# Kernel tuning notes

Hardware: AMD Instinct MI355X
Metric: run time of the kernel (lower is better)

Reference implementation:

```python
import math
import jax
import jax.numpy as jnp
from jax import lax

D_MODEL = 1024
BATCH = 16
SEQ = 2048
DEPTH = 2
DEC_BATCH = 8
DEC_SEQ = 64
PAST_LEN = 4096

CHUNK = 64
EPS = 1e-6
N_BRANCH = 4
D_BR = 512
D_A = 512
G_A = 4
CH_A = D_A // G_A
MLP_CHUNK = 128
D_B = 512
S5_GROUP = 16
G_B = D_B // S5_GROUP
P_B = 64
H_C = 4
DK_C = 64
DV_C = 128
D_C = H_C * DV_C
GATE_RANK = 16
GATE_TAU = 16.0
H_D = 4
DH_D = 64
D_D = H_D * 2 * DH_D
Q_BLOCK = 128
D_FF = 2816
CONV_W = 3
IN_SPLITS = (D_A, D_A, D_B, H_C * DK_C, H_C * DK_C, D_C, GATE_RANK, D_C,
             H_D * 2 * DH_D, H_D * 2 * DH_D, D_D, N_BRANCH * D_MODEL)
N_IN = sum(IN_SPLITS)


def rms_norm(x, g):
    xf = x.astype(jnp.float32)
    y = xf * lax.rsqrt(jnp.mean(xf * xf, axis=-1, keepdims=True) + EPS)
    return (y * g.astype(jnp.float32)).astype(x.dtype)


def split_in(proj):
    pts, acc = [], 0
    for s in IN_SPLITS[:-1]:
        acc += s
        pts.append(acc)
    return jnp.split(proj, pts, axis=-1)


def gmlp_mix(a_u, a_v, v_g, ws, bs):
    B, T, _ = a_u.shape
    u = jax.nn.gelu(a_u)
    v = rms_norm(jax.nn.gelu(a_v), v_g)
    L = min(MLP_CHUNK, T)
    n = T // L
    causal = jnp.tril(jnp.ones((L, L), dtype=bool))
    w = jnp.where(causal, ws[:, :L, :L], 0)
    vg = v.reshape(B, n, L, G_A, CH_A)
    mixed = jnp.einsum('gts,bnsgc->bntgc', w, vg) + jnp.transpose(bs[:, :L])[None, None, :, :, None]
    return u * mixed.reshape(B, T, D_A), v


def _complex_affine_combine(e1, e2):
    a1r, a1i, b1r, b1i = e1
    a2r, a2i, b2r, b2i = e2
    return (a1r * a2r - a1i * a2i, a1r * a2i + a1i * a2r,
            a2r * b1r - a2i * b1i + b2r, a2r * b1i + a2i * b1r + b2i)


def s5_mix(x, h0_re, h0_im, lam_re, lam_im, log_dt, b_re, b_im, c_re, c_im, d_skip, w_glu, b_glu):
    B, T, _ = x.shape
    f32 = jnp.float32
    xf = x.astype(f32)
    lr, li = lam_re.astype(f32), lam_im.astype(f32)
    dt = jnp.exp(log_dt.astype(f32))[:, None]
    mag = jnp.exp(lr * dt)
    ar, ai = mag * jnp.cos(li * dt), mag * jnp.sin(li * dt)
    den = lr * lr + li * li
    nr, ni = ar - 1.0, ai
    kr, ki = (nr * lr + ni * li) / den, (ni * lr - nr * li) / den
    br_, bi_ = b_re.astype(f32), b_im.astype(f32)
    bbar_re = kr[..., None] * br_ - ki[..., None] * bi_
    bbar_im = kr[..., None] * bi_ + ki[..., None] * br_
    xg = xf.reshape(B, T, G_B, S5_GROUP)
    bu_re = jnp.einsum('gpc,btgc->tbgp', bbar_re, xg)
    bu_im = jnp.einsum('gpc,btgc->tbgp', bbar_im, xg)
    a_re = jnp.broadcast_to(ar[None, None], (T, 1, G_B, P_B))
    a_im = jnp.broadcast_to(ai[None, None], (T, 1, G_B, P_B))
    ca_re, ca_im, s_re, s_im = lax.associative_scan(_complex_affine_combine, (a_re, a_im, bu_re, bu_im), axis=0)
    h0r, h0i = h0_re.astype(f32)[None], h0_im.astype(f32)[None]
    h_re = s_re + ca_re * h0r - ca_im * h0i
    h_im = s_im + ca_re * h0i + ca_im * h0r
    y = (jnp.einsum('gcp,tbgp->btgc', c_re.astype(f32), h_re)
         - jnp.einsum('gcp,tbgp->btgc', c_im.astype(f32), h_im))
    y = y.reshape(B, T, D_B) + d_skip.astype(f32) * xf
    z = jax.nn.gelu(y)
    out = z * jax.nn.sigmoid(z @ w_glu.astype(f32) + b_glu.astype(f32))
    return out.astype(x.dtype), h_re[-1], h_im[-1]


def gla_mix(q, k, v, log_a, S0):
    B, T = q.shape[:2]
    L = min(CHUNK, T)
    n = T // L

    def to_chunks(t):
        return t.reshape(B, n, L, H_C, t.shape[-1]).transpose(1, 0, 3, 2, 4)

    causal = jnp.tril(jnp.ones((L, L), dtype=bool))

    def step(S, inp):
        qc, kc, vc, gc = inp
        b = jnp.cumsum(gc, axis=2)
        qe = qc * jnp.exp(b)
        ke = kc * jnp.exp(-b)
        att = jnp.where(causal, jnp.einsum('bhid,bhjd->bhij', qe, ke), 0.0)
        o = jnp.einsum('bhij,bhjv->bhiv', att, vc) + jnp.einsum('bhid,bhdv->bhiv', qe, S)
        bl = b[:, :, -1:, :]
        S_new = (jnp.exp(bl[:, :, 0, :])[..., None] * S
                 + jnp.einsum('bhjd,bhjv->bhdv', kc * jnp.exp(bl - b), vc))
        return S_new, o

    S_fin, o = lax.scan(step, S0, (to_chunks(q), to_chunks(k), to_chunks(v), to_chunks(log_a)))
    return o.transpose(1, 0, 3, 2, 4).reshape(B, T, H_C, DV_C), S_fin


def diff_core(q, k, v, lam, mask):
    s = jnp.einsum('bqhcd,bkhcd->bhcqk', q, k) * (DH_D ** -0.5)
    if mask is not None:
        s = jnp.where(mask, s, -jnp.inf)
    p = jax.nn.softmax(s, axis=-1)
    att = p[:, :, 0] - lam * p[:, :, 1]
    return jnp.einsum('bhqk,bkhv->bqhv', att, v)


def diff_attn_prompt(q, k, v, lam):
    B, T = q.shape[:2]
    nb = T // Q_BLOCK
    qb = q.reshape(B, nb, Q_BLOCK, H_D, 2, DH_D).transpose(1, 0, 2, 3, 4, 5)
    kchunk = jnp.arange(T) // CHUNK

    def one(args):
        qblk, i = args
        qchunk = (i * Q_BLOCK + jnp.arange(Q_BLOCK)) // CHUNK
        mask = kchunk[None, :] <= qchunk[:, None]
        return diff_core(qblk, k, v, lam, mask)

    o = lax.map(one, (qb, jnp.arange(nb)))
    return o.transpose(1, 0, 2, 3, 4).reshape(B, T, H_D, 2 * DH_D)


def conv_ffn(x, prev, w_up, conv_w, conv_b, w_down):
    T = x.shape[1]
    up = x @ w_up
    hp = jnp.concatenate([prev.astype(up.dtype), up], axis=1)
    c = conv_b + sum(conv_w[j] * hp[:, j:j + T] for j in range(CONV_W))
    gate, val = jnp.split(c, 2, axis=-1)
    return (jax.nn.silu(gate) * val) @ w_down, hp[:, T:]


def trunk_layer(x, pl, layer_idx, st, prompt):
    B, T, _ = x.shape
    f32 = jnp.float32
    h = rms_norm(x, pl['norm1_g'])
    (a_u, a_v, s5_in, c_q, c_k, c_v, c_code, c_r,
     d_q, d_k, d_v, gate_logits) = split_in(h @ pl['w_in'])
    ya, v_rows = gmlp_mix(a_u, a_v, pl['gmlp_v_g'], pl['gmlp_ws'], pl['gmlp_bs'])
    yb, ssm_re, ssm_im = s5_mix(s5_in, st['ssm_re'], st['ssm_im'], pl['s5_lam_re'], pl['s5_lam_im'],
                                pl['s5_log_dt'], pl['s5_b_re'], pl['s5_b_im'], pl['s5_c_re'], pl['s5_c_im'],
                                pl['s5_d'], pl['s5_w_glu'], pl['s5_b_glu'])
    qg = c_q.astype(f32).reshape(B, T, H_C, DK_C) * (DK_C ** -0.5)
    kg = c_k.astype(f32).reshape(B, T, H_C, DK_C)
    vg = c_v.astype(f32).reshape(B, T, H_C, DV_C)
    log_a = jax.nn.log_sigmoid((c_code @ pl['gla_w_alpha'] + pl['gla_b_alpha']).astype(f32)) / GATE_TAU
    og, gla_S = gla_mix(qg, kg, vg, log_a.reshape(B, T, H_C, DK_C), st['gla'].astype(f32))
    yc = (rms_norm(og, pl['gla_norm_g']) * jax.nn.silu(c_r.astype(f32).reshape(B, T, H_C, DV_C)))
    yc = yc.reshape(B, T, D_C).astype(x.dtype)
    lam_init = 0.8 - 0.6 * math.exp(-0.3 * layer_idx)
    dl = pl['diff_lambda'].astype(f32)
    lam = jnp.exp(jnp.sum(dl[0] * dl[1])) - jnp.exp(jnp.sum(dl[2] * dl[3])) + lam_init
    dq = rms_norm(d_q.astype(f32).reshape(B, T, H_D, 2, DH_D), pl['diff_qnorm_g'])
    dk = rms_norm(d_k.astype(f32).reshape(B, T, H_D, 2, DH_D), pl['diff_knorm_g'])
    dv = d_v.astype(f32).reshape(B, T, H_D, 2 * DH_D)
    if prompt:
        od = diff_attn_prompt(dq, dk, dv, lam)
    else:
        k_all = jnp.concatenate([st['k'].astype(f32), dk], axis=1)
        v_all = jnp.concatenate([st['v'].astype(f32), dv], axis=1)
        od = diff_core(dq, k_all, v_all, lam, None)
    yd = (rms_norm(od, pl['diff_subln_g']) * (1.0 - lam_init)).reshape(B, T, D_D).astype(x.dtype)
    gl = (gate_logits + pl['b_gate']).reshape(B, T, N_BRANCH, D_MODEL)
    ys = (ya, yb, yc, yd)
    merged = sum(jax.nn.sigmoid(gl[:, :, b]) * (ys[b] @ pl['w_branch'][b]) for b in range(N_BRANCH))
    x = x + merged @ pl['w_out']
    f, conv_rows = conv_ffn(rms_norm(x, pl['norm2_g']), st['ffn_conv'], pl['ffn_w_up'],
                            pl['ffn_conv_w'], pl['ffn_conv_b'], pl['ffn_w_down'])
    x = x + f
    new = dict(diff_k=dk.astype(x.dtype), diff_v=dv.astype(x.dtype), ssm_re=ssm_re.astype(x.dtype),
               ssm_im=ssm_im.astype(x.dtype), gla=gla_S.astype(x.dtype), ffn_conv=conv_rows,
               gmlp_v=v_rows)
    return x, new


def setup_inputs(seed: int = 0) -> dict:
    key = jax.random.key(seed)
    ks = iter(jax.random.split(key, 64))
    f32 = jnp.float32

    def nrm(shape, scale=1.0):
        return scale * jax.random.normal(next(ks), shape, f32)

    def gain(shape):
        return 1.0 + nrm(shape, 0.02)

    return {
        'x_prompt': nrm((BATCH, SEQ, D_MODEL)),
        'x_sample': nrm((DEC_BATCH, DEC_SEQ, D_MODEL)),
        'cache_diff_k': nrm((DEPTH, DEC_BATCH, PAST_LEN, H_D, 2, DH_D)),
        'cache_diff_v': nrm((DEPTH, DEC_BATCH, PAST_LEN, H_D, 2 * DH_D)),
        'state_ssm_re': nrm((DEPTH, DEC_BATCH, G_B, P_B), 0.1),
        'state_ssm_im': nrm((DEPTH, DEC_BATCH, G_B, P_B), 0.1),
        'state_gla': nrm((DEPTH, DEC_BATCH, H_C, DK_C, DV_C), 0.3),
        'state_ffn_conv': nrm((DEPTH, DEC_BATCH, CONV_W - 1, 2 * D_FF)),
        'norm1_g': gain((DEPTH, D_MODEL)),
        'w_in': nrm((DEPTH, D_MODEL, N_IN), D_MODEL ** -0.5),
        'b_gate': nrm((DEPTH, N_BRANCH * D_MODEL), 0.1),
        'gmlp_v_g': gain((DEPTH, D_A)),
        'gmlp_ws': nrm((DEPTH, G_A, MLP_CHUNK, MLP_CHUNK), 0.5 * MLP_CHUNK ** -0.5),
        'gmlp_bs': 1.0 + nrm((DEPTH, G_A, MLP_CHUNK), 0.1),
        's5_lam_re': -0.5 + nrm((DEPTH, G_B, P_B), 0.01),
        's5_lam_im': jnp.pi * jnp.arange(P_B, dtype=f32) + nrm((DEPTH, G_B, P_B), 0.01),
        's5_log_dt': jax.random.uniform(next(ks), (DEPTH, G_B), f32, math.log(1e-3), math.log(1e-1)),
        's5_b_re': nrm((DEPTH, G_B, P_B, S5_GROUP), (2 * S5_GROUP) ** -0.5),
        's5_b_im': nrm((DEPTH, G_B, P_B, S5_GROUP), (2 * S5_GROUP) ** -0.5),
        's5_c_re': nrm((DEPTH, G_B, S5_GROUP, P_B), P_B ** -0.5),
        's5_c_im': nrm((DEPTH, G_B, S5_GROUP, P_B), P_B ** -0.5),
        's5_d': nrm((DEPTH, D_B)),
# ... rest of the reference not shown
```

## Files before the change

kernel.hip:

```cpp
#include <hip/hip_runtime.h>
#include <hip/hip_cooperative_groups.h>
#include <cstdio>
namespace cg = cooperative_groups;

#define LAS __attribute__((address_space(3)))
#define DEV __device__ __forceinline__
typedef unsigned short u16;
typedef short bf16x8 __attribute__((ext_vector_type(8)));
typedef float f32x4 __attribute__((ext_vector_type(4)));
typedef float f32x2 __attribute__((ext_vector_type(2)));
typedef unsigned u32x4 __attribute__((ext_vector_type(4)));
typedef unsigned u32x2 __attribute__((ext_vector_type(2)));

constexpr int MTP = 32768, MT = 33280;
constexpr int NINP = 8960;
constexpr int NMIX = 19;
constexpr int GATE0 = 4864;
constexpr float EPS = 1e-6f;
constexpr float LOG2E = 1.4426950408889634f;

constexpr size_t O_Y = 0, O_DKP = 34078720, O_DVP = 67633152, O_SREP = 101187584, O_SIMP = 101253120, O_GLAP = 101318656,
                 O_FCP = 102367232, O_DKS = 102727680, O_DVS = 103251968, O_SRES = 103776256, O_SIMS = 103809024, O_GLAS = 103841792,
                 O_FCS = 104366080, O_GMV = 104546304;

constexpr size_t SZ_H = (size_t)MT * 1024 * 2;
constexpr size_t SZ_HALF = (size_t)MT * 512 * 2;
constexpr size_t W_H = 0;
constexpr size_t W_P1 = W_H + SZ_H;
constexpr size_t W_P2 = W_P1 + SZ_H;
constexpr size_t W_S5 = W_P2 + SZ_H;
constexpr size_t W_GVT = W_S5 + SZ_HALF;
constexpr size_t W_CQ = W_GVT + SZ_HALF;
constexpr size_t W_CK = W_CQ + SZ_HALF / 2;
constexpr size_t W_CVT = W_CK + SZ_HALF / 2;
constexpr size_t W_CODE = W_CVT + SZ_HALF;
constexpr size_t W_DKP = W_CODE + (size_t)MT * 16 * 4;
constexpr size_t W_DKS = W_DKP + (size_t)MTP * 512 * 2;
constexpr size_t W_DVTP = W_DKS + (size_t)8 * 4160 * 512 * 2;
constexpr size_t W_DVTS = W_DVTP + (size_t)MTP * 512 * 2;
constexpr size_t W_ROWSQ = W_DVTS + (size_t)8 * 4160 * 512 * 2;
constexpr size_t W_MISC = W_ROWSQ + (size_t)MT * 4;
constexpr size_t W_WIN = W_MISC + 4096;
constexpr size_t W_WBR = W_WIN + (size_t)NINP * 1024 * 2;
constexpr size_t W_WOUT = W_WBR + (size_t)2 * 1024 * 1024 * 2;
constexpr size_t W_WGLU = W_WOUT + (size_t)1024 * 1024 * 2;
constexpr size_t W_WUP = W_WGLU + (size_t)512 * 512 * 2;
constexpr size_t W_WDN = W_WUP + (size_t)5632 * 1024 * 2;
constexpr size_t W_MFS = W_WDN + (size_t)1024 * 2816 * 2;
constexpr size_t W_BAR = W_MFS + (size_t)512 * 1024 * 4;
constexpr size_t W_END = W_BAR + 16384;
constexpr size_t W_MERGED = W_CQ;
constexpr size_t W_SCR = W_DKP;
constexpr size_t W_ACT = W_P1;
constexpr size_t W_HEAD = W_DVTP;
constexpr size_t W_TAIL = W_HEAD + (size_t)520 * 2 * 5632 * 4;
static_assert(W_TAIL + (size_t)520 * 2 * 5632 * 4 <= W_ROWSQ, "head/tail alias");
static_assert((size_t)MT * 2816 * 2 <= W_CQ - W_P1, "act alias");

struct Params { const float* in[38]; float* out; unsigned char* ws; };
typedef const __attribute__((address_space(4))) Params CP;

DEV int tid_o() { int t = threadIdx.x; asm volatile("" : "+v"(t)); return t; }
DEV int bid_o() { int t = blockIdx.x; asm volatile("" : "+s"(t)); return t; }
DEV float bf2f(u16 v) { return __uint_as_float(((unsigned)v) << 16); }
typedef __bf16 b16x2 __attribute__((ext_vector_type(2)));
DEV unsigned pk2(float lo, float hi) { const f32x2 v = {lo, hi}; const b16x2 r = __builtin_convertvector(v, b16x2); return __builtin_bit_cast(unsigned, r); }
DEV u16 f2bf(float v) { return (u16)(pk2(v, 0.f) & 0xffffu); }
DEV float fsigmoid(float x) { return __builtin_amdgcn_rcpf(1.f + __expf(-x)); }
DEV float fsilu(float x) { return x * fsigmoid(x); }
DEV float fgelu(float x) { return x * fsigmoid(1.5957691216057308f * (x + 0.044715f * x * x * x)); }
DEV float flogsig(float x) { return fminf(x, 0.f) - __logf(1.f + __expf(-fabsf(x))); }
DEV f32x4 mfma16(bf16x8 a, bf16x8 b, f32x4 c) { return __builtin_amdgcn_mfma_f32_16x16x32_bf16(a, b, c, 0, 0, 0); }
DEV u32x2 pk4(f32x4 v) { u32x2 r; r.x = pk2(v[0], v[1]); r.y = pk2(v[2], v[3]); return r; }
DEV float red_fq(float v) { v += __shfl_xor(v, 16); v += __shfl_xor(v, 32); return v; }
DEV float wave_sum(float v) { for (int o = 32; o; o >>= 1) v += __shfl_xor(v, o); return v; }

namespace pg8 {
constexpr int BM = 256, BK = 64, HALF = 128, HTB = HALF * BK * 2, NXCD = 8, WGM = 8;
DEV int lds_byte(int r, int c) { const int st = (r >> 4) * 2 + (c >> 5), rr = r & 15, cc = c & 31, ob = rr * 64 + cc * 2; return st * 1024 + (ob ^ (((ob >> 9) & 1) << 5)); }
DEV void stage_rc(int b, int& R, int& C) { const int st = b / 1024, sb = b % 1024, swz = sb ^ (((sb >> 9) & 1) << 5); R = (st >> 1) * 16 + swz / 64; C = (st & 1) * 32 + (swz % 64) / 2; }
struct GUnit { const char* A; const char* B; int nt, pm, pn, kind; };
struct TileOrder {
    int nM, nN, nwg, G, c;
    DEV void init(int nM_, int nN_, int G_, int c_) { nM = nM_; nN = nN_; nwg = nM * nN; G = G_; c = c_; }
    DEV bool tile(int i, int& pm, int& pn) const {
        const long L = (long)i * G + c; if (L >= nwg) return false;
        int wgid = (int)L; { const int q = nwg / NXCD, r = nwg % NXCD, xcd = wgid % NXCD, off = wgid / NXCD; wgid = (xcd < r ? xcd * (q + 1) : r * (q + 1) + (xcd - r) * q) + off; }
        const int nig = WGM * nN, gid = wgid / nig, fm = gid * WGM, gsz = (nM - fm) < WGM ? (nM - fm) : WGM;
        pm = fm + ((wgid % nig) % gsz); pn = (wgid % nig) / gsz; return true;
    }
};
struct TailSched {
    TileOrder T; const char* A; const char* B; int ld, nt, npiece, ntp;
    DEV bool next(int i, GUnit& u) const { int pm, pn;
        if (T.tile(i, pm, pn)) { u.pm = pm; u.pn = pn; u.kind = 0; u.nt = nt; u.A = A + (size_t)pm * 256 * ld * 2; u.B = B + (size_t)pn * 256 * ld * 2; return true; }
        const int i0 = (T.nwg - T.c + T.G - 1) / T.G; const int j = (i - i0) * T.G + T.c; if (j >= 8 * npiece) return false;
        const int tile = j / npiece, kp = j % npiece; pm = 128 + (tile >> 2); pn = tile & 3; u.pm = pm; u.pn = pn; u.kind = 1; u.nt = ntp;
        u.A = A + (size_t)pm * 256 * ld * 2 + (size_t)kp * ntp * 128; u.B = B + (size_t)pn * 256 * ld * 2 + (size_t)kp * ntp * 128; return true; }
};
struct PlainSched {
    TileOrder T; const char* A; const char* B; int ld, nt;
    DEV bool next(int i, GUnit& u) const { int pm, pn; if (!T.tile(i, pm, pn)) return false; u.pm = pm; u.pn = pn; u.kind = 0; u.nt = nt;
        u.A = A + (size_t)pm * 256 * ld * 2; u.B = B + (size_t)pn * 256 * ld * 2; return true; }
// ... 155 lines not shown
                    if (smp) { const int rs_ = row - MTP; o = out + O_DKS + (size_t)l * 262144 + (size_t)rs_ * 512; kb = (u16*)(ws + W_DKS) + ((size_t)(rs_ >> 6) * 4160 + 4096 + (rs_ & 63)) * 512; }
                    else { o = out + O_DKP + (size_t)l * 16777216 + (size_t)row * 512; kb = (u16*)(ws + W_DKP) + (size_t)row * 512; }
                    FOR_BN { const f32x4 v = acc[ai][bj][m][n] * rs * gv[bj][n]; const int d = hh * 64 + 32 * bj + 16 * n + 4 * fq;
                        *(f32x4*)(o + d) = v; *(u32x2*)(kb + d) = pk4(v); } } }
        } else {
            if (wc == 0) { float* C = (float*)(ws + W_CODE);
                FOR_AM { const int row = rowb + ai * 128 + m * 16; *(f32x4*)(C + (size_t)row * 16 + 4 * fq) = acc[ai][0][m][0]; } }
        }
    }
};

struct EpiGlu {
    unsigned char* ws; const float* bias;
    DEV void operator()(const AccT& acc, const GUnit& u, int wr, int wc, int fr, int fq) const {
        const u16* Z = (const u16*)(ws + W_S5); u16* P1 = (u16*)(ws + W_P1);
        const int rowb = u.pm * 256 + wr * 64 + fr, cb = u.pn * 256 + wc * 32 + 4 * fq;
        FOR_AM { const int row = rowb + ai * 128 + m * 16; FOR_BN { const int col = cb + bj * 128 + n * 16;
            const f32x4 bv = *(const f32x4*)(bias + col); const u32x2 zz = *(const u32x2*)(Z + (size_t)row * 512 + col);
            f32x4 z; z[0] = __uint_as_float(zz.x << 16); z[1] = __uint_as_float(zz.x & 0xffff0000u); z[2] = __uint_as_float(zz.y << 16); z[3] = __uint_as_float(zz.y & 0xffff0000u);
            f32x4 v = acc[ai][bj][m][n] + bv;
            for (int e = 0; e < 4; ++e) v[e] = z[e] * fsigmoid(v[e]);
            *(u32x2*)(P1 + (size_t)row * 1024 + 512 + col) = pk4(v); } }
    }
};

struct MergeSched {
    pg8::TileOrder T; unsigned char* ws;
    DEV void fill(GUnit& u, int pm, int pn, int b, int sub) const {
        u.pm = pm; u.pn = pn;
        if (sub) { u.nt = 16; u.A = (const char*)ws + W_H + (size_t)pm * 256 * 2048; u.B = (const char*)ws + W_WIN + (size_t)(GATE0 + b * 1024 + pn * 256) * 2048; }
        else { u.nt = 8; u.A = (const char*)ws + (b < 2 ? W_P1 : W_P2) + (size_t)pm * 256 * 2048 + (b & 1) * 1024;
               u.B = (const char*)ws + W_WBR + (size_t)(b >> 1) * 1024 * 2048 + (size_t)pn * 256 * 2048 + (b & 1) * 1024; }
    }
    DEV bool next(int i, GUnit& u) const {
        int pm, pn;
        if (T.tile(i >> 3, pm, pn)) { const int s = i & 7; u.kind = s; fill(u, pm, pn, s >> 1, s & 1); return true; }
        const int i0 = (T.nwg - T.c + T.G - 1) / T.G; const int jj = i - 8 * i0; const int job = (jj >> 1) * T.G + T.c; if (job >= 32) return false;
        const int tile = job >> 2, b = job & 3; u.kind = 8 + 2 * b + (jj & 1); fill(u, 128 + (tile >> 2), tile & 3, b, jj & 1); return true;
    }
};
struct EpiMerge {
    unsigned char* ws; const float* bgate;
    DEV void operator()(const AccT& acc, const GUnit& u, int wr, int wc, int fr, int fq) const {
        u32x4* sT = (u32x4*)(ws + W_SCR) + (size_t)bid_o() * 16 * 512 + tid_o();
        u32x4* sS = (u32x4*)(ws + W_SCR + (size_t)32 * 1024 * 1024) + (size_t)bid_o() * 16 * 512 + tid_o();
        const int s = u.kind & 7, b = s >> 1; const bool smp = u.kind >= 8;
        if (!(s & 1)) {
#pragma unroll
            for (int q = 0; q < 16; ++q) { const int ai = q >> 3, bj = (q >> 2) & 1, m = q & 3; const u32x2 lo = pk4(acc[ai][bj][m][0]), hi = pk4(acc[ai][bj][m][1]);
                u32x4 w; w.x = lo.x; w.y = lo.y; w.z = hi.x; w.w = hi.y; sT[q * 512] = w; }
        } else {
            u16* MG = (u16*)(ws + W_MERGED);
            const int rowb = u.pm * 256 + wr * 64 + fr, cb = u.pn * 256 + wc * 32 + 4 * fq;
            const bool ldS = b > 0 && !smp;
            u32x4 twq[3], swq[3];
#pragma unroll
            for (int q = 0; q < 2; ++q) { twq[q] = sT[q * 512]; swq[q] = (u32x4){0u, 0u, 0u, 0u}; if (ldS) swq[q] = sS[q * 512]; }
#pragma unroll
            for (int q = 0; q < 16; ++q) { const int ai = q >> 3, bj = (q >> 2) & 1, m = q & 3; __builtin_amdgcn_sched_barrier(0);
                if (q + 2 < 16) { twq[(q + 2) % 3] = sT[(q + 2) * 512]; swq[(q + 2) % 3] = (u32x4){0u, 0u, 0u, 0u}; if (ldS) swq[(q + 2) % 3] = sS[(q + 2) * 512]; }
                const u32x4 tw = twq[q % 3], sw = swq[q % 3];
                const unsigned tws[4] = {tw.x, tw.y, tw.z, tw.w}; const unsigned sws[4] = {sw.x, sw.y, sw.z, sw.w};
                f32x4 r[2];
#pragma unroll
                for (int n = 0; n < 2; ++n) { const int col = cb + bj * 128 + n * 16; const f32x4 bv = *(const f32x4*)(bgate + b * 1024 + col);
                    f32x4 v = acc[ai][bj][m][n] + bv;
#pragma unroll
                    for (int e = 0; e < 4; ++e) { const unsigned tt = tws[n * 2 + (e >> 1)], st = sws[n * 2 + (e >> 1)];
                        const float tv = (e & 1) ? __uint_as_float(tt & 0xffff0000u) : __uint_as_float(tt << 16);
                        const float sv = (e & 1) ? __uint_as_float(st & 0xffff0000u) : __uint_as_float(st << 16);
                        v[e] = fsigmoid(v[e]) * tv + sv; }
                    r[n] = v; }
                if (smp) { float* mf = (float*)(ws + W_MFS) + (size_t)(rowb + ai * 128 + m * 16 - MTP) * 1024 + cb + bj * 128;
#pragma unroll
                    for (int n = 0; n < 2; ++n)
#pragma unroll
                        for (int e = 0; e < 4; ++e) atomicAdd(mf + n * 16 + e, r[n][e]); }
                else if (b < 3) { const u32x2 lo = pk4(r[0]), hi = pk4(r[1]); u32x4 w; w.x = lo.x; w.y = lo.y; w.z = hi.x; w.w = hi.y; sS[q * 512] = w; }
                else { const int row = rowb + ai * 128 + m * 16;
#pragma unroll
                    for (int n = 0; n < 2; ++n) *(u32x2*)(MG + (size_t)row * 1024 + cb + bj * 128 + n * 16) = pk4(r[n]); } }
        }
    }
};

struct EpiRes {
    float* xb; const float* xin_p; const float* xin_s;
    DEV void operator()(const AccT& acc, const GUnit& u, int wr, int wc, int fr, int fq) const {
        const int rowb = u.pm * 256 + wr * 64 + fr, cb = u.pn * 256 + wc * 32 + 4 * fq;
        if (u.kind == 1) {
            FOR_AM { const int row = rowb + ai * 128 + m * 16; FOR_BN { float* d = xb + (size_t)row * 1024 + cb + bj * 128 + n * 16;
#pragma unroll
                for (int e = 0; e < 4; ++e) atomicAdd(d + e, acc[ai][bj][m][n][e]); } }
            return; }
        FOR_AM { const int row = rowb + ai * 128 + m * 16;
            const float* src = xin_p ? (row < MTP ? xin_p + (size_t)row * 1024 : xin_s + (size_t)(row - MTP) * 1024) : xb + (size_t)row * 1024;
            FOR_BN { const int col = cb + bj * 128 + n * 16; *(f32x4*)(xb + (size_t)row * 1024 + col) = *(const f32x4*)(src + col) + acc[ai][bj][m][n]; } }
    }
};

DEV float dpp_prev1(float cur, float prevm) {
    const int o = __builtin_amdgcn_update_dpp(0, __float_as_int(prevm), 0x121, 0xf, 0xf, false);
    return __int_as_float(__builtin_amdgcn_update_dpp(o, __float_as_int(cur), 0x111, 0xf, 0xf, false));
}
DEV float dpp_prev2(float cur, float prevm) {
    const int o = __builtin_amdgcn_update_dpp(0, __float_as_int(prevm), 0x122, 0xf, 0xf, false);
    return __int_as_float(__builtin_amdgcn_update_dpp(o, __float_as_int(cur), 0x112, 0xf, 0xf, false));
}
struct EpiUp {
    unsigned char* ws; const float* cw; const float* cbias;
    DEV void operator()(const AccT& acc, const GUnit& u, int wr, int wc, int fr, int fq) const {
        u16* ACT = (u16*)(ws + W_ACT); float* HEAD = (float*)(ws + W_HEAD); float* TAIL = (float*)(ws + W_TAIL);
        const int f0 = u.pn * 128 + wc * 32 + 4 * fq;
#pragma unroll
// ... 26 lines not shown
        const int tile = j >> 8, tc = j & 255;
        if (tile < 10) return j;
        if (tile < 12) return j + 16;
        if (tile < 16) { const int perm = ((tc >> 5) & 3) * 64 + (tc >> 7) * 32 + (tc & 31); return (tile < 14 ? 3088 : 3600) + (tile & 1) * 256 + perm; }
        if (tile < 18) return j + 16;
        if (tile == 18) return tc < 16 ? 2560 + tc : -1;
        return 4624 + (j - GATE0);
    }
    { const int q = j >> 8, tc = j & 255; return tc < 128 ? 128 * q + tc : 2816 + 128 * q + (tc - 128); }
}
template <int MAP> DEV void conv_T(u16* dst, int dst_ld, int K, int Nd, const float* src, int src_ld, int gt, int GT) {
    const int total = Nd * (K >> 3);
    for (int idx = gt; idx < total; idx += GT) { const int j = idx % Nd, kb = idx / Nd; const int sc = src_col<MAP>(j);
        float v[8];
#pragma unroll
        for (int i = 0; i < 8; ++i) v[i] = sc >= 0 ? src[(size_t)(kb * 8 + i) * src_ld + sc] : 0.f;
        u32x4 w; w.x = pk2(v[0], v[1]); w.y = pk2(v[2], v[3]); w.z = pk2(v[4], v[5]); w.w = pk2(v[6], v[7]);
        *(u32x4*)(dst + (size_t)j * dst_ld + kb * 8) = w; }
}
DEV void norm_rows(const float* xp, const float* xs, const float* g, u16* H) {
    const int tid = tid_o(); const int lane = tid & 63; const int gw = bid_o() * 8 + (tid >> 6), GW = gridDim.x * 8;
    f32x4 gv[4];
#pragma unroll
    for (int i = 0; i < 4; ++i) gv[i] = *(const f32x4*)(g + (lane + 64 * i) * 4);
    for (int row = gw; row < MT; row += GW) {
        const float* src = row < MTP ? xp + (size_t)row * 1024 : xs + (size_t)(row - MTP) * 1024;
        f32x4 v[4]; float ss = 0.f;
#pragma unroll
        for (int i = 0; i < 4; ++i) { v[i] = *(const f32x4*)(src + (lane + 64 * i) * 4); ss += v[i][0] * v[i][0] + v[i][1] * v[i][1] + v[i][2] * v[i][2] + v[i][3] * v[i][3]; }
        ss = wave_sum(ss); const float rs = __builtin_amdgcn_rsqf(ss * (1.f / 1024.f) + EPS);
#pragma unroll
        for (int i = 0; i < 4; ++i) *(u32x2*)(H + (size_t)row * 1024 + (lane + 64 * i) * 4) = pk4(v[i] * rs * gv[i]);
    }
}

DEV void phaseA(CP& p, int l) {
    unsigned char* ws = p.ws;
    const int gt = bid_o() * 512 + tid_o(), GT = gridDim.x * 512;
    conv_T<1>((u16*)(ws + W_WIN), 1024, 1024, NINP, p.in[9] + (size_t)l * 1024 * 8720, 8720, gt, GT);
    for (int b = 0; b < 4; ++b) conv_T<0>((u16*)(ws + W_WBR) + (size_t)(b >> 1) * 1024 * 1024 + (b & 1) * 512, 1024, 512, 1024, p.in[31] + (size_t)(l * 4 + b) * 512 * 1024, 1024, gt, GT);
    conv_T<0>((u16*)(ws + W_WOUT), 1024, 1024, 1024, p.in[32] + (size_t)l * 1024 * 1024, 1024, gt, GT);
    conv_T<0>((u16*)(ws + W_WGLU), 512, 512, 512, p.in[22] + (size_t)l * 512 * 512, 512, gt, GT);
    conv_T<2>((u16*)(ws + W_WUP), 1024, 1024, 5632, p.in[34] + (size_t)l * 1024 * 5632, 5632, gt, GT);
    conv_T<0>((u16*)(ws + W_WDN), 2816, 2816, 1024, p.in[37] + (size_t)l * 2816 * 1024, 1024, gt, GT);
    for (int b = 0; b < 8; ++b) conv_T<0>((u16*)(ws + W_DVTS) + (size_t)b * 512 * 4160, 4160, 4096, 512, p.in[3] + ((size_t)(l * 8 + b) * 4096) * 512, 512, gt, GT);
    {
        const float* ck = p.in[2] + (size_t)l * 8 * 4096 * 512; u16* dk = (u16*)(ws + W_DKS);
        for (int idx = gt; idx < 8 * 4096 * 64; idx += GT) { const int b = idx >> 18, rem = idx & 262143, key = rem >> 6, c8 = (rem & 63) * 8;
            const f32x4 a = *(const f32x4*)(ck + ((size_t)(b * 4096 + key)) * 512 + c8), c = *(const f32x4*)(ck + ((size_t)(b * 4096 + key)) * 512 + c8 + 4);
            u32x4 w; w.x = pk2(a[0], a[1]); w.y = pk2(a[2], a[3]); w.z = pk2(c[0], c[1]); w.w = pk2(c[2], c[3]);
            *(u32x4*)(dk + ((size_t)b * 4160 + key) * 512 + c8) = w; }
    }
    { float* rq = (float*)(ws + W_ROWSQ); for (int i = gt; i < MT; i += GT) rq[i] = 0.f; }
    { f32x4* mf = (f32x4*)(ws + W_MFS); for (int i = gt; i < 512 * 256; i += GT) mf[i] = (f32x4){0.f, 0.f, 0.f, 0.f}; }
    if (l == 0) { const f32x4* xs = (const f32x4*)p.in[1]; f32x4* xo = (f32x4*)(p.out + (size_t)MTP * 1024); for (int i = gt; i < 512 * 256; i += GT) xo[i] = xs[i]; }
    if (gt == 0) {
        unsigned* misc = (unsigned*)(ws + W_MISC); misc[l] = 0u;
        const float* dl = p.in[29] + l * 256; float s1 = 0.f, s2 = 0.f;
        for (int i = 0; i < 64; ++i) { s1 += dl[i] * dl[64 + i]; s2 += dl[128 + i] * dl[192 + i]; }
        const float lam_init = 0.8f - 0.6f * expf(-0.3f * (float)l);
        ((float*)misc)[8 + 2 * l] = expf(s1) - expf(s2) + lam_init; ((float*)misc)[9 + 2 * l] = lam_init;
    }
    if (l == 0) norm_rows(p.in[0], p.in[1], p.in[8], (u16*)(ws + W_H));
    else norm_rows(p.out, p.out + (size_t)MTP * 1024, p.in[8] + 1024, (u16*)(ws + W_H));
}

DEV void attn_item(CP& p, int l, LAS unsigned char* lds, int grp, int b, int h, int qp) {
    unsigned char* ws = p.ws;
    const int tid = tid_o(), w = tid >> 6, lane = tid & 63, fr = lane & 15, fq = lane >> 4, c = w >> 2, qs = w & 3;
    const int Tk = grp ? 4160 : 2048, nkv = grp ? 65 : 2 * qp + 2;
    const int nact = grp ? (qs < 2 ? 65 : 0) : (qs < 2 ? nkv - 1 : nkv);
    const int rowbase = grp ? MTP + b * 64 : b * 2048 + qp * 128;
    const u16* Kb = grp ? (const u16*)(ws + W_DKS) + (size_t)b * 4160 * 512 : (const u16*)(ws + W_DKP) + (size_t)b * 2048 * 512;
    const u16* Vb = grp ? (const u16*)(ws + W_DVTS) + ((size_t)b * 512 + h * 128) * 4160 : (const u16*)(ws + W_DVTP) + ((size_t)b * 512 + h * 128) * 2048;
    u16* P2 = (u16*)(ws + W_P2);
    bf16x8 qf[2][2];
    if (nact > 0) {
#pragma unroll
        for (int r = 0; r < 2; ++r)
#pragma unroll
            for (int kk = 0; kk < 2; ++kk) qf[r][kk] = *(const bf16x8*)(P2 + (size_t)(rowbase + 32 * qs + 16 * r + fr) * 1024 + 512 + h * 128 + c * 64 + kk * 32 + fq * 8);
    } else {
#pragma unroll
        for (int r = 0; r < 2; ++r)
#pragma unroll
            for (int kk = 0; kk < 2; ++kk) qf[r][kk] = (bf16x8){0, 0, 0, 0, 0, 0, 0, 0};
    }
    constexpr int STG = 36864;
    int gK[2], lK[2], gV[2], lV[2];
#pragma unroll
    for (int i = 0; i < 2; ++i) { const int ch = tid + 512 * i; const int key = ch >> 4, part = ch & 15; gK[i] = key * 512 + h * 128 + part * 8; lK[i] = (((part >> 3) * 64 + key) * 72 + (part & 7) * 8) * 2;
        const int v = ch >> 3, kp = (ch & 7) * 8; gV[i] = v * Tk + kp; lV[i] = (128 * 72 + v * 72 + kp) * 2; }
    u32x4 rk[2], rv[2];
#pragma unroll
    for (int i = 0; i < 2; ++i) { rk[i] = *(const u32x4*)(Kb + gK[i]); rv[i] = *(const u32x4*)(Vb + gV[i]); }
#pragma unroll
    for (int i = 0; i < 2; ++i) { *(LAS u32x4*)(lds + lK[i]) = rk[i]; *(LAS u32x4*)(lds + lV[i]) = rv[i]; }
    __syncthreads();
    f32x4 O[2][8];
#pragma unroll
    for (int r = 0; r < 2; ++r)
#pragma unroll
        for (int i = 0; i < 8; ++i) O[r][i] = (f32x4){0.f, 0.f, 0.f, 0.f};
    float mrun[2] = {-1e30f, -1e30f}, lrun[2] = {0.f, 0.f};
    for (int kt = 0; kt < nkv; ++kt) {
        const bool more = kt + 1 < nkv;
// ... 239 lines not shown
#pragma unroll
        for (int t2 = 0; t2 < 2; ++t2) xsk[t2] = *(const u32x2*)(X + (size_t)(r0 + 16 * t2 + fr) * 512 + g * 16 + 4 * fq);
        f32x4 bur[2][4], bui[2][4];
#pragma unroll
        for (int tt = 0; tt < 2; ++tt)
#pragma unroll
            for (int pt = 0; pt < 4; ++pt) { bur[tt][pt] = mfma16(xF[tt], breF[pt], (f32x4){0.f, 0.f, 0.f, 0.f}); bui[tt][pt] = mfma16(xF[tt], bimF[pt], (f32x4){0.f, 0.f, 0.f, 0.f}); }
#pragma unroll
        for (int pt = 0; pt < 4; ++pt) {
            float er = 0.f, ei = 0.f;
#pragma unroll
            for (int k = 0; k < 8; ++k) { const float ur = bur[k >> 2][pt][k & 3], ui = bui[k >> 2][pt][k & 3]; const float nr = ar[pt] * er - ai[pt] * ei + ur, ni = ar[pt] * ei + ai[pt] * er + ui; er = nr; ei = ni; }
            float cr = Hr[pt], ci = Hi[pt], mr = cr, mi = ci;
#pragma unroll
            for (int q = 0; q < 4; ++q) { const float Er = __shfl(er, fr + 16 * q), Ei = __shfl(ei, fr + 16 * q);
                const float nr = a8r[pt] * cr - a8i[pt] * ci + Er, ni = a8r[pt] * ci + a8i[pt] * cr + Ei; cr = nr; ci = ni;
                if (q + 1 == fq) { mr = cr; mi = ci; } }
            Hr[pt] = cr; Hi[pt] = ci;
            float hr = mr, hi = mi;
#pragma unroll
            for (int k = 0; k < 8; ++k) { const float ur = bur[k >> 2][pt][k & 3], ui = bui[k >> 2][pt][k & 3]; const float nr = ar[pt] * hr - ai[pt] * hi + ur, ni = ar[pt] * hi + ai[pt] * hr + ui; hr = nr; hi = ni;
                HT[(8 * fq + k) * 136 + 16 * pt + fr] = f2bf(hr); HT[(8 * fq + k) * 136 + 64 + 16 * pt + fr] = f2bf(hi); }
        }
        asm volatile("s_waitcnt lgkmcnt(0)" ::: "memory");
        f32x4 y[2];
#pragma unroll
        for (int t2 = 0; t2 < 2; ++t2) { y[t2] = (f32x4){0.f, 0.f, 0.f, 0.f};
#pragma unroll
            for (int ks = 0; ks < 4; ++ks) { const bf16x8 hf = *(const LAS bf16x8*)(HT + (16 * t2 + fr) * 136 + 32 * ks + 8 * fq); y[t2] = mfma16(cF[ks], hf, y[t2]); } }
#pragma unroll
        for (int t2 = 0; t2 < 2; ++t2) { u16* xp = X + (size_t)(r0 + 16 * t2 + fr) * 512 + g * 16 + 4 * fq; const u32x2 xx = xsk[t2];
            f32x4 xv; xv[0] = __uint_as_float(xx.x << 16); xv[1] = __uint_as_float(xx.x & 0xffff0000u); xv[2] = __uint_as_float(xx.y << 16); xv[3] = __uint_as_float(xx.y & 0xffff0000u);
            f32x4 z = y[t2] + dsk * xv;
#pragma unroll
            for (int e = 0; e < 4; ++e) z[e] = fgelu(z[e]);
            *(u32x2*)xp = pk4(z); }
        asm volatile("" ::: "memory");
    }
    if (fq == 0) { float* ore = p.out + (grp ? O_SRES + (size_t)l * 16384 + ((size_t)b * 32 + g) * 64 : O_SREP + (size_t)l * 32768 + ((size_t)b * 32 + g) * 64);
        float* oim = p.out + (grp ? O_SIMS + (size_t)l * 16384 + ((size_t)b * 32 + g) * 64 : O_SIMP + (size_t)l * 32768 + ((size_t)b * 32 + g) * 64);
#pragma unroll
        for (int pt = 0; pt < 4; ++pt) { ore[16 * pt + fr] = Hr[pt]; oim[16 * pt + fr] = Hi[pt]; } }
    __syncthreads();
}

DEV void gmlp_item(CP& p, int l, LAS unsigned char* lds, int grp, int b, int n, int g) {
    unsigned char* ws = p.ws;
    const int tid = tid_o(), w = tid >> 6, lane = tid & 63, fr = lane & 15, fq = lane >> 4;
    const int L = grp ? 64 : 128, T = grp ? 64 : 2048; const int rowbase = grp ? MTP + b * 64 : b * 2048 + n * 128;
    LAS u16* WT = (LAS u16*)lds; LAS u16* GT = WT + 128 * 136; LAS float* RS = (LAS float*)(GT + 128 * 136);
    const float* rowsq = (const float*)(ws + W_ROWSQ);
    if (tid < L) RS[tid] = __builtin_amdgcn_rsqf(rowsq[rowbase + tid] * (1.f / 512.f) + EPS);
    const u16* GV = (const u16*)(ws + W_GVT) + (grp ? (size_t)16 * 512 * 2048 : 0) + ((size_t)b * 512 + g * 128) * T + (grp ? 0 : n * 128);
    const int cpr = L / 8;
    for (int chn = tid; chn < 128 * cpr; chn += 512) { const int c = chn / cpr, kp = (chn % cpr) * 8; *(LAS u32x4*)(GT + c * 136 + kp) = *(const u32x4*)(GV + (size_t)c * T + kp); }
    __syncthreads();
    const float* wsrc = p.in[12] + (size_t)(l * 4 + g) * 128 * 128;
    for (int idx = tid; idx < L * L; idx += 512) { const int t = idx / L, s = idx % L; const float v = s <= t ? wsrc[t * 128 + s] * RS[s] : 0.f; WT[t * 136 + s] = f2bf(v); }
    __syncthreads();
    const f32x4 gvg = *(const f32x4*)(p.in[11] + l * 512 + g * 128 + 16 * w + 4 * fq);
    u16* P1 = (u16*)(ws + W_P1);
    for (int tt = 0; tt < L / 16; ++tt) { f32x4 a = (f32x4){0.f, 0.f, 0.f, 0.f};
        for (int ks = 0; ks < L / 32; ++ks) { if (32 * ks > 16 * tt + 15) break;
            const bf16x8 gf = *(const LAS bf16x8*)(GT + (16 * w + fr) * 136 + 32 * ks + 8 * fq), wf = *(const LAS bf16x8*)(WT + (16 * tt + fr) * 136 + 32 * ks + 8 * fq); a = mfma16(gf, wf, a); }
        const int t = 16 * tt + fr; const float bsv = p.in[13][(size_t)(l * 4 + g) * 128 + t];
        u16* up = P1 + (size_t)(rowbase + t) * 1024 + g * 128 + 16 * w + 4 * fq; const u32x2 uu = *(const u32x2*)up;
        f32x4 u; u[0] = __uint_as_float(uu.x << 16); u[1] = __uint_as_float(uu.x & 0xffff0000u); u[2] = __uint_as_float(uu.y << 16); u[3] = __uint_as_float(uu.y & 0xffff0000u);
        *(u32x2*)up = pk4(u * (a * gvg + bsv)); }
    if (grp) {
        float* o = p.out + O_GMV + (size_t)l * 262144 + (size_t)b * 64 * 512; const float* gg = p.in[11] + l * 512 + g * 128;
        for (int idx = tid; idx < 64 * 128; idx += 512) { const int t = idx >> 7, c = idx & 127; o[(size_t)t * 512 + g * 128 + c] = bf2f(GT[c * 136 + t]) * RS[t] * gg[c]; }
    }
    __syncthreads();
}

DEV void phaseMix(CP& p, int l, LAS unsigned char* lds) {
    unsigned* ctr = (unsigned*)(p.ws + W_MISC) + l;
    LAS int* slot = (LAS int*)(lds + 160 * 1024 - 16);
    for (;;) {
        if (tid_o() == 0) *slot = (int)atomicAdd(ctr, 1u);
        __syncthreads();
        int it = __builtin_amdgcn_readfirstlane(*slot);
        __syncthreads();
        if (it >= 2304) break;
        int kind, grp = 0, a0, a1, a2 = 0;
        if (it < 64) { kind = 0; a0 = it >> 2; a1 = it & 3; }
        else if (it < 128) { it -= 64; kind = 1; a0 = it >> 2; a1 = it & 3; }
        else if (it < 160) { it -= 128; kind = 2; grp = 1; a0 = it >> 2; a1 = it & 3; }
        else if (it < 1184) { it -= 160; kind = 2; a2 = 15 - (it >> 6); a0 = (it & 63) >> 2; a1 = it & 3; }
        else if (it < 2208) { it -= 1184; kind = 3; a0 = it >> 6; a2 = (it >> 2) & 15; a1 = it & 3; }
        else if (it < 2240) { it -= 2208; kind = 0; grp = 1; a0 = it >> 2; a1 = it & 3; }
        else if (it < 2272) { it -= 2240; kind = 1; grp = 1; a0 = it >> 2; a1 = it & 3; }
        else { it -= 2272; kind = 3; grp = 1; a0 = it >> 2; a1 = it & 3; }
        asm volatile("" : "+s"(kind), "+s"(grp), "+s"(a0), "+s"(a1), "+s"(a2));
        if (kind == 0) {
#ifndef NO_S5
            s5_item(p, l, lds, grp, a0, a1);
#endif
        } else if (kind == 1) {
#ifndef NO_GLA
#ifdef GLA_SAMPLE_ONLY
            if (grp)
#endif
            gla_item(p, l, lds, grp, a0, a1);
#endif
        } else if (kind == 2) {
#ifndef NO_ATT
            attn_item(p, l, lds, grp, a0, a1, a2);
#endif
        } else {
#ifndef NO_GMLP
            gmlp_item(p, l, lds, grp, a0, a2, a1);
#endif
        }
    }
}

DEV void phaseFix(CP& p, int l) {
    unsigned char* ws = p.ws; const int gt = bid_o() * 512 + tid_o(), GT = gridDim.x * 512;
    const float* HEAD = (const float*)(ws + W_HEAD); const float* TAIL = (const float*)(ws + W_TAIL); u16* ACT = (u16*)(ws + W_ACT);
    const float* cw = p.in[35] + (size_t)l * 3 * 5632; const float* cb = p.in[36] + (size_t)l * 5632;
    for (int idx = gt; idx < 520 * 2816; idx += GT) { const int slab = idx / 2816, f = idx % 2816;
        float c0[2], c1[2];
#pragma unroll
// ... 187 lines not shown
```

Before: 5.338 ms.

## Precompute masked bf16 gMLP spatial weights and batch-prefetch gMLP item operands

The masked causal gMLP spatial weight is now converted to bf16 once per layer in phase A and kept in a new workspace buffer, instead of being converted from fp32 and masked inside every gMLP work item. The per-row rmsnorm scale moves from the weight columns onto the gated-value tile. All global loads for an item (gate values, weights, residual rows, bias) are issued together into registers before one barrier, so their latencies overlap. The merge epilogue's software-prefetch ring for scratch tiles is dropped in favour of direct loads, which may expose more latency there, and the extra registers may reduce occupancy. Applying the scale to the gated values changes where bf16 rounding happens.

```diff
diff --git a/kernel.hip b/kernel.hip
--- a/kernel.hip
+++ b/kernel.hip
@@ -48,7 +48,8 @@
 constexpr size_t W_WDN = W_WUP + (size_t)5632 * 1024 * 2;
 constexpr size_t W_MFS = W_WDN + (size_t)1024 * 2816 * 2;
 constexpr size_t W_BAR = W_MFS + (size_t)512 * 1024 * 4;
-constexpr size_t W_END = W_BAR + 16384;
+constexpr size_t W_WM = W_BAR + 16384;
+constexpr size_t W_END = W_WM + (size_t)4 * 128 * 128 * 2;
 constexpr size_t W_MERGED = W_CQ;
 constexpr size_t W_SCR = W_DKP;
 constexpr size_t W_ACT = W_P1;
@@ -310,14 +311,9 @@
         } else {
             u16* MG = (u16*)(ws + W_MERGED);
             const int rowb = u.pm * 256 + wr * 64 + fr, cb = u.pn * 256 + wc * 32 + 4 * fq;
-            const bool ldS = b > 0 && !smp;
-            u32x4 twq[3], swq[3];
-#pragma unroll
-            for (int q = 0; q < 2; ++q) { twq[q] = sT[q * 512]; swq[q] = (u32x4){0u, 0u, 0u, 0u}; if (ldS) swq[q] = sS[q * 512]; }
 #pragma unroll
             for (int q = 0; q < 16; ++q) { const int ai = q >> 3, bj = (q >> 2) & 1, m = q & 3; __builtin_amdgcn_sched_barrier(0);
-                if (q + 2 < 16) { twq[(q + 2) % 3] = sT[(q + 2) * 512]; swq[(q + 2) % 3] = (u32x4){0u, 0u, 0u, 0u}; if (ldS) swq[(q + 2) % 3] = sS[(q + 2) * 512]; }
-                const u32x4 tw = twq[q % 3], sw = swq[q % 3];
+                const u32x4 tw = sT[q * 512]; u32x4 sw = (u32x4){0u, 0u, 0u, 0u}; if (b > 0 && !smp) sw = sS[q * 512];
                 const unsigned tws[4] = {tw.x, tw.y, tw.z, tw.w}; const unsigned sws[4] = {sw.x, sw.y, sw.z, sw.w};
                 f32x4 r[2];
 #pragma unroll
@@ -450,6 +446,7 @@
             *(u32x4*)(dk + ((size_t)b * 4160 + key) * 512 + c8) = w; }
     }
     { float* rq = (float*)(ws + W_ROWSQ); for (int i = gt; i < MT; i += GT) rq[i] = 0.f; }
+    { const float* wsp = p.in[12] + (size_t)l * 4 * 128 * 128; u16* wm = (u16*)(ws + W_WM); for (int i = gt; i < 4 * 128 * 128; i += GT) { const int t = (i >> 7) & 127, s2 = i & 127; wm[i] = f2bf(s2 <= t ? wsp[i] : 0.f); } }
     { f32x4* mf = (f32x4*)(ws + W_MFS); for (int i = gt; i < 512 * 256; i += GT) mf[i] = (f32x4){0.f, 0.f, 0.f, 0.f}; }
     if (l == 0) { const f32x4* xs = (const f32x4*)p.in[1]; f32x4* xo = (f32x4*)(p.out + (size_t)MTP * 1024); for (int i = gt; i < 512 * 256; i += GT) xo[i] = xs[i]; }
     if (gt == 0) {
@@ -795,24 +792,39 @@
     const float* rowsq = (const float*)(ws + W_ROWSQ);
     if (tid < L) RS[tid] = __builtin_amdgcn_rsqf(rowsq[rowbase + tid] * (1.f / 512.f) + EPS);
     const u16* GV = (const u16*)(ws + W_GVT) + (grp ? (size_t)16 * 512 * 2048 : 0) + ((size_t)b * 512 + g * 128) * T + (grp ? 0 : n * 128);
-    const int cpr = L / 8;
-    for (int chn = tid; chn < 128 * cpr; chn += 512) { const int c = chn / cpr, kp = (chn % cpr) * 8; *(LAS u32x4*)(GT + c * 136 + kp) = *(const u32x4*)(GV + (size_t)c * T + kp); }
+    const u16* WM = (const u16*)(ws + W_WM) + (size_t)g * 128 * 128;
+    const int cshift = grp ? 3 : 4, nchunk = 128 << cshift, nwch = L << cshift;
+    u16* P1 = (u16*)(ws + W_P1);
+    u32x4 gq[4], wq[4];
+#pragma unroll
+    for (int i = 0; i < 4; ++i) { const int chn = tid + 512 * i; const int cg_ = chn < nchunk ? chn : 0, cw_ = chn < nwch ? chn : 0;
+        gq[i] = *(const u32x4*)(GV + (size_t)(cg_ >> cshift) * T + (cg_ & ((1 << cshift) - 1)) * 8);
+        wq[i] = *(const u32x4*)(WM + (size_t)(cw_ >> cshift) * 128 + (cw_ & ((1 << cshift) - 1)) * 8); }
+    u32x2 uq[8]; float bq[8];
+    const int ntt = L >> 4;
+#pragma unroll
+    for (int tt = 0; tt < 8; ++tt) { const int t = tt < ntt ? 16 * tt + fr : fr; uq[tt] = *(const u32x2*)(P1 + (size_t)(rowbase + t) * 1024 + g * 128 + 16 * w + 4 * fq); bq[tt] = p.in[13][(size_t)(l * 4 + g) * 128 + t]; }
+    const f32x4 gvg = *(const f32x4*)(p.in[11] + l * 512 + g * 128 + 16 * w + 4 * fq);
     __syncthreads();
-    const float* wsrc = p.in[12] + (size_t)(l * 4 + g) * 128 * 128;
-    for (int idx = tid; idx < L * L; idx += 512) { const int t = idx / L, s = idx % L; const float v = s <= t ? wsrc[t * 128 + s] * RS[s] : 0.f; WT[t * 136 + s] = f2bf(v); }
+#pragma unroll
+    for (int i = 0; i < 4; ++i) { const int chn = tid + 512 * i;
+        if (chn < nchunk) { const int c = chn >> cshift, kp = (chn & ((1 << cshift) - 1)) * 8; const unsigned gw[4] = {gq[i].x, gq[i].y, gq[i].z, gq[i].w}; u32x4 o;
+            unsigned ow[4];
+#pragma unroll
+            for (int k = 0; k < 4; ++k) ow[k] = pk2(__uint_as_float(gw[k] << 16) * RS[kp + 2 * k], __uint_as_float(gw[k] & 0xffff0000u) * RS[kp + 2 * k + 1]);
+            o.x = ow[0]; o.y = ow[1]; o.z = ow[2]; o.w = ow[3]; *(LAS u32x4*)(GT + c * 136 + kp) = o; }
+        if (chn < nwch) { const int t = chn >> cshift, kp = (chn & ((1 << cshift) - 1)) * 8; *(LAS u32x4*)(WT + t * 136 + kp) = wq[i]; } }
     __syncthreads();
-    const f32x4 gvg = *(const f32x4*)(p.in[11] + l * 512 + g * 128 + 16 * w + 4 * fq);
-    u16* P1 = (u16*)(ws + W_P1);
-    for (int tt = 0; tt < L / 16; ++tt) { f32x4 a = (f32x4){0.f, 0.f, 0.f, 0.f};
+#pragma unroll
+    for (int tt = 0; tt < 8; ++tt) { if (tt < ntt) { f32x4 a = (f32x4){0.f, 0.f, 0.f, 0.f};
         for (int ks = 0; ks < L / 32; ++ks) { if (32 * ks > 16 * tt + 15) break;
             const bf16x8 gf = *(const LAS bf16x8*)(GT + (16 * w + fr) * 136 + 32 * ks + 8 * fq), wf = *(const LAS bf16x8*)(WT + (16 * tt + fr) * 136 + 32 * ks + 8 * fq); a = mfma16(gf, wf, a); }
-        const int t = 16 * tt + fr; const float bsv = p.in[13][(size_t)(l * 4 + g) * 128 + t];
-        u16* up = P1 + (size_t)(rowbase + t) * 1024 + g * 128 + 16 * w + 4 * fq; const u32x2 uu = *(const u32x2*)up;
-        f32x4 u; u[0] = __uint_as_float(uu.x << 16); u[1] = __uint_as_float(uu.x & 0xffff0000u); u[2] = __uint_as_float(uu.y << 16); u[3] = __uint_as_float(uu.y & 0xffff0000u);
-        *(u32x2*)up = pk4(u * (a * gvg + bsv)); }
+        const int t = 16 * tt + fr;
+        f32x4 u; u[0] = __uint_as_float(uq[tt].x << 16); u[1] = __uint_as_float(uq[tt].x & 0xffff0000u); u[2] = __uint_as_float(uq[tt].y << 16); u[3] = __uint_as_float(uq[tt].y & 0xffff0000u);
+        *(u32x2*)(P1 + (size_t)(rowbase + t) * 1024 + g * 128 + 16 * w + 4 * fq) = pk4(u * (a * gvg + bq[tt])); } }
     if (grp) {
         float* o = p.out + O_GMV + (size_t)l * 262144 + (size_t)b * 64 * 512; const float* gg = p.in[11] + l * 512 + g * 128;
-        for (int idx = tid; idx < 64 * 128; idx += 512) { const int t = idx >> 7, c = idx & 127; o[(size_t)t * 512 + g * 128 + c] = bf2f(GT[c * 136 + t]) * RS[t] * gg[c]; }
+        for (int idx = tid; idx < 64 * 128; idx += 512) { const int t = idx >> 7, c = idx & 127; o[(size_t)t * 512 + g * 128 + c] = bf2f(GT[c * 136 + t]) * gg[c]; }
     }
     __syncthreads();
 }
```

New measurement: 5.123 ms. 1.04x faster.
